# Kernel tuning notes

Hardware: AMD Instinct MI355X
Metric: run time of the kernel (lower is better)

## Reference

```python
"""Bidirectional hybrid encoder layer (Hymba-style parallel head groups).

One layer = one adaLN-modulated pre-RMSNorm mixer sub-layer whose mixing width is
split into two head groups reading the same normalised input:
  A) multi-scale centred pooling mixer (PoolFormer style, 4 channel groups, windows 2/4/8/16)
  B) bidirectional real-gated linear recurrent unit (Griffin RG-LRU) after a centred width-4
     depthwise convolution, one scan per direction with its own gates / decay, summed.
Each group has a SiLU gate path (Mamba-block widening); the gated group outputs are
concatenated and mapped by one output projection; residual add gated by adaLN; final RMSNorm.

Inputs:  x (BATCH, SEQ, D_MODEL) float32, c (BATCH, D_MODEL) float32, plus parameters.
Output:  (BATCH, SEQ, D_MODEL).
"""
import jax, jax.numpy as jnp
from jax import lax

D_MODEL = 2048
BATCH = 4
SEQ = 2048
DEPTH = 1

D_MIX = D_MODEL
W_POOL = D_MIX // 2
W_LRU = D_MIX - W_POOL
POOL_WINDOWS = (2, 4, 8, 16)
N_POOL_GROUPS = len(POOL_WINDOWS)
POOL_GROUP = W_POOL // N_POOL_GROUPS
N_LRU_HEADS = 4
LRU_HEAD = W_LRU // N_LRU_HEADS
N_DIR = 2
CONV_WIDTH = 4
LRU_C = 8.0
EPS = 1e-6


def rms_norm(x, g):
    xf = x.astype(jnp.float32)
    y = xf * lax.rsqrt(jnp.mean(xf * xf, axis=-1, keepdims=True) + EPS)
    return (y * g.astype(jnp.float32)).astype(x.dtype)


def pool_mixer(u, w_pool, b_pool, pool_scale):
    B, S, _ = u.shape
    uf = u.astype(jnp.float32)
    cs = jnp.concatenate([jnp.zeros((B, 1, W_POOL), jnp.float32), jnp.cumsum(uf, axis=1)], axis=1)
    t = jnp.arange(S)
    outs = []
    for g, w in enumerate(POOL_WINDOWS):
        lo = w // 2
        hi = w - lo - 1
        start = jnp.maximum(t - lo, 0)
        end = jnp.minimum(t + hi, S - 1) + 1
        csg = cs[..., g * POOL_GROUP:(g + 1) * POOL_GROUP]
        total = csg[:, end, :] - csg[:, start, :]
        cnt = (end - start).astype(jnp.float32)[None, :, None]
        outs.append(total / cnt - uf[..., g * POOL_GROUP:(g + 1) * POOL_GROUP])
    pooled = jnp.stack(outs, axis=2).astype(u.dtype)
    mixed = jnp.einsum('bsgp,gpq->bsgq', pooled, w_pool) + b_pool
    return mixed.reshape(B, S, W_POOL) * pool_scale


def centred_dwconv(u, conv_w, conv_b):
    S = u.shape[1]
    left = CONV_WIDTH // 2
    up = jnp.pad(u, ((0, 0), (left, CONV_WIDTH - left - 1), (0, 0)))
    out = conv_b
    for k in range(CONV_WIDTH):
        out = out + up[:, k:k + S, :] * conv_w[k]
    return out


def linear_scan(a, b, reverse):
    def combine(l, r):
        a_l, b_l = l
        a_r, b_r = r
        return a_l * a_r, a_r * b_l + b_r
    _, h = lax.associative_scan(combine, (a, b), axis=1, reverse=reverse)
    return h


def bidir_rg_lru(u, w_gate, b_gate, lru_lambda):
    B, S, _ = u.shape
    uh = u.reshape(B, S, N_LRU_HEADS, LRU_HEAD)
    gates = jnp.einsum('bshc,nhce->nbshe', uh, w_gate) + b_gate[:, None, None]
    gates = jax.nn.sigmoid(gates.astype(jnp.float32))
    r = gates[..., :LRU_HEAD].reshape(N_DIR, B, S, W_LRU)
    i = gates[..., LRU_HEAD:].reshape(N_DIR, B, S, W_LRU)
    log_a = -LRU_C * r * jax.nn.softplus(-lru_lambda.astype(jnp.float32))[:, None, None, :]
    a = jnp.exp(log_a)
    mult = jnp.sqrt(-jnp.expm1(2.0 * log_a))
    bx = mult * i * u.astype(jnp.float32)[None]
    h_f = linear_scan(a[0], bx[0], reverse=False)
    h_b = linear_scan(a[1], bx[1], reverse=True)
    return (h_f + h_b).astype(u.dtype)


def setup_inputs(seed: int = 0) -> dict:
    key = jax.random.key(seed)
    ks = jax.random.split(key, 24)
    f32 = jnp.float32
    nrm = lambda k, shape, s: jax.random.normal(k, shape, f32) * s
    a0 = jax.random.uniform(ks[14], (DEPTH, N_DIR, W_LRU), f32, 0.9, 0.999)
    p = a0 ** (1.0 / LRU_C)
    lru_lambda = jnp.log(p) - jnp.log1p(-p)
    return {
        "x": nrm(ks[0], (BATCH, SEQ, D_MODEL), 1.0),
        "c": nrm(ks[1], (BATCH, D_MODEL), 1.0),
        "norm_g": 1.0 + nrm(ks[2], (DEPTH, D_MODEL), 0.02),
        "w_ada": nrm(ks[3], (DEPTH, D_MODEL, 3 * D_MODEL), 0.5 * D_MODEL ** -0.5),
        "b_ada": nrm(ks[4], (DEPTH, 3 * D_MODEL), 0.02),
        "w_in": nrm(ks[5], (DEPTH, D_MODEL, 2 * D_MIX), D_MODEL ** -0.5),
        "b_in": nrm(ks[6], (DEPTH, 2 * D_MIX), 0.02),
        "w_pool": nrm(ks[7], (DEPTH, N_POOL_GROUPS, POOL_GROUP, POOL_GROUP), POOL_GROUP ** -0.5),
        "b_pool": nrm(ks[8], (DEPTH, N_POOL_GROUPS, POOL_GROUP), 0.02),
        "pool_scale": 1.0 + nrm(ks[9], (DEPTH, W_POOL), 0.1),
        "conv_w": nrm(ks[10], (DEPTH, CONV_WIDTH, W_LRU), CONV_WIDTH ** -0.5),
        "conv_b": nrm(ks[11], (DEPTH, W_LRU), 0.02),
        "w_gate": nrm(ks[12], (DEPTH, N_DIR, N_LRU_HEADS, LRU_HEAD, 2 * LRU_HEAD), LRU_HEAD ** -0.5),
        "b_gate": nrm(ks[13], (DEPTH, N_DIR, N_LRU_HEADS, 2 * LRU_HEAD), 0.02),
        "lru_lambda": lru_lambda,
        "out_norm_pool_g": 1.0 + nrm(ks[15], (DEPTH, W_POOL), 0.02),
        "out_norm_lru_g": 1.0 + nrm(ks[16], (DEPTH, W_LRU), 0.02),
        "w_out": nrm(ks[17], (DEPTH, D_MIX, D_MODEL), D_MIX ** -0.5),
        "b_out": nrm(ks[18], (DEPTH, D_MODEL), 0.02),
        "final_norm_g": 1.0 + nrm(ks[19], (D_MODEL,), 0.02),
    }


def reference(x, c, norm_g, w_ada, b_ada, w_in, b_in, w_pool, b_pool, pool_scale,
              conv_w, conv_b, w_gate, b_gate, lru_lambda, out_norm_pool_g, out_norm_lru_g,
              w_out, b_out, final_norm_g):
    c_act = jax.nn.silu(c)
    for l in range(DEPTH):
        mod = c_act @ w_ada[l] + b_ada[l]
        shift, scale, gate = jnp.split(mod, 3, axis=-1)
        h = rms_norm(x, norm_g[l]) * (1.0 + scale[:, None, :]) + shift[:, None, :]
        z = h @ w_in[l] + b_in[l]
        u_pool = z[..., :W_POOL]
        u_lru = z[..., W_POOL:D_MIX]
        g_pool = z[..., D_MIX:D_MIX + W_POOL]
        g_lru = z[..., D_MIX + W_POOL:]
        y_pool = pool_mixer(u_pool, w_pool[l], b_pool[l], pool_scale[l])
        y_lru = bidir_rg_lru(centred_dwconv(u_lru, conv_w[l], conv_b[l]),
                             w_gate[l], b_gate[l], lru_lambda[l])
        y_pool = rms_norm(y_pool, out_norm_pool_g[l]) * jax.nn.silu(g_pool)
        y_lru = rms_norm(y_lru, out_norm_lru_g[l]) * jax.nn.silu(g_lru)
        y = jnp.concatenate([y_pool, y_lru], axis=-1) @ w_out[l] + b_out[l]
        x = x + gate[:, None, :] * y
    return rms_norm(x, final_norm_g)
```

## Files before the change

kernel.hip:

```cpp
#include <hip/hip_runtime.h>
#include <hip/hip_cooperative_groups.h>
#include <cstdio>
#include <cstdint>
namespace cg = cooperative_groups;

#ifndef MK_N_LAUNCHES
#define MK_N_LAUNCHES 1
#endif
#ifndef PROBE_MASK
#define PROBE_MASK 256
#endif

namespace pg8 {
#define PG8_LAS __attribute__((address_space(3)))
typedef unsigned short bf16_t;
typedef short bf16x8 __attribute__((ext_vector_type(8)));
typedef float f32x4 __attribute__((ext_vector_type(4)));
typedef unsigned u32x4 __attribute__((ext_vector_type(4)));
typedef unsigned u32x2 __attribute__((ext_vector_type(2)));
constexpr int BM = 256, BK = 64, HALF = 128, HTB = HALF * BK * 2, STAGE_BYTES = 8 * HTB, NXCD = 8, WGM = 8;

__host__ __device__ __forceinline__ int lds_byte(int r, int c) { const int st = (r >> 4) * 2 + (c >> 5), rr = r & 15, cc = c & 31, ob = rr * 64 + cc * 2; return st * 1024 + (ob ^ (((ob >> 9) & 1) << 5)); }
__host__ __device__ __forceinline__ void stage_rc(int b, int& R, int& C) { const int st = b / 1024, sb = b % 1024, swz = sb ^ (((sb >> 9) & 1) << 5); R = (st >> 1) * 16 + swz / 64; C = (st & 1) * 32 + (swz % 64) / 2; }
__host__ __device__ __forceinline__ int perm32(int rho) { const int n = rho >> 4, i = rho & 15; return 8 * (i >> 2) + 4 * n + (i & 3); }
// ... 291 lines not shown
            PG8_BAR; PG8_WAIT_L(0); PG8_MMA(0, 1, At, B1); PG8_BAR;
            PG8_LDA(At, 1, 1); PG8_STAGE(PG8_SA(1, 0), a3, voffA);
            PG8_BAR; PG8_WAIT_L(0); PG8_MMA(1, 0, At, B0); PG8_BAR; PG8_SCHED;
            PG8_STAGE(PG8_SB(1, 1), b3 + hsB, voffB);
            PG8_WAIT_V(6); PG8_BAR; PG8_MMA(1, 1, At, B1); PG8_BAR;
            }
        }
        if constexpr (ALIGN_EPI) { if (wr == 0) PG8_BAR; }
        if constexpr (!Epi::AFTER_DRAIN) { E(acc, cur, wr, wc, fr, fq); S.done(cur); }
        if (!has_next) break;
#pragma unroll
        for (int a = 0; a < 2; ++a)
#pragma unroll
            for (int b = 0; b < 2; ++b)
#pragma unroll
                for (int m = 0; m < 4; ++m)
#pragma unroll
                    for (int n = 0; n < 2; ++n) acc[a][b][m][n] = (f32x4){0.f, 0.f, 0.f, 0.f};
        cur = nxt; cA = nA; cB = nB; ++ui;
        if constexpr (ALIGN_EPI) { if (wr == 1) PG8_BAR; }
    }
    PG8_WAIT_V(0);
    if constexpr (!ALIGN_EPI) { if (wr == 0) PG8_BAR; }
    PG8_BAR;
    if constexpr (Epi::AFTER_DRAIN) { E.fused(acc, cur, wr, wc, fr, fq, lds, wid, lane); S.done(cur); }
#undef PG8_APTR
#undef PG8_SA
#undef PG8_SB
#undef PG8_STAGE
#undef PG8_LDA
#undef PG8_LDB
#undef PG8_MMA
#undef PG8_WAIT_V
#undef PG8_WAIT_L
#undef PG8_BAR
#undef PG8_SCHED
}
}

constexpr int NWAVES = 8, NTHR = NWAVES * 64;
constexpr int DM = 2048, NB = 4, SEQ = 2048, MROWS = NB * SEQ;
constexpr int WP = 1024, WL = 1024, NZ = 4096;
constexpr int CHUNK = 128, NCHUNK = SEQ / CHUNK;
constexpr float EPS = 1e-6f;
constexpr int KC_MOD = 8;

constexpr size_t MiB = 1u << 20;
constexpr size_t WS_MODP = 1 * MiB;
constexpr size_t WS_GATE = 2 * MiB;
constexpr size_t WS_SLOT = 3 * MiB;
constexpr size_t WS_SP8 = 2 * MiB + 512 * 1024;
constexpr size_t WS_AGG = 4 * MiB;
constexpr size_t WS_WIN = 8 * MiB;
constexpr size_t WS_WOUT = 24 * MiB;
constexpr size_t WS_WGATE = 32 * MiB;
constexpr size_t WS_WPOOL = 34 * MiB;
constexpr size_t WS_H = 36 * MiB;
constexpr size_t WS_Z = 68 * MiB;
constexpr size_t WS_UC = 132 * MiB;
constexpr size_t WS_POOLED = 148 * MiB;
constexpr size_t WS_GT = 164 * MiB;
constexpr size_t WS_YP = 228 * MiB;
constexpr size_t WS_END = 244 * MiB;
constexpr size_t WS_HLF = WS_H, WS_HLB = WS_H + 16 * MiB, WS_PF = WS_GT + 32 * MiB, WS_PB = WS_WIN, WS_A2 = WS_GT;

constexpr int LDS_BYTES = 147456;

#define LAS __attribute__((address_space(3)))
typedef unsigned short bf16;
typedef float f32x4 __attribute__((ext_vector_type(4)));
typedef unsigned u32x4 __attribute__((ext_vector_type(4)));
typedef unsigned u32x2 __attribute__((ext_vector_type(2)));

__device__ __forceinline__ unsigned f2bf(float f) { unsigned u = __builtin_bit_cast(unsigned, f); return (u + 0x7fffu + ((u >> 16) & 1u)) >> 16; }
__device__ __forceinline__ unsigned pk2(float lo, float hi) { return pg8::cvt_pk_bf16(lo, hi); }
__device__ __forceinline__ float bflo(unsigned w) { return __builtin_bit_cast(float, w << 16); }
__device__ __forceinline__ float bfhi(unsigned w) { return __builtin_bit_cast(float, w & 0xffff0000u); }
__device__ __forceinline__ float bf1(bf16 h) { return __builtin_bit_cast(float, (unsigned)h << 16); }
__device__ __forceinline__ void unpack8(const u32x4 w, float (&f)[8]) { f[0] = bflo(w.x); f[1] = bfhi(w.x); f[2] = bflo(w.y); f[3] = bfhi(w.y); f[4] = bflo(w.z); f[5] = bfhi(w.z); f[6] = bflo(w.w); f[7] = bfhi(w.w); }
__device__ __forceinline__ u32x4 pack8(const float (&f)[8]) { u32x4 w; w.x = pk2(f[0], f[1]); w.y = pk2(f[2], f[3]); w.z = pk2(f[4], f[5]); w.w = pk2(f[6], f[7]); return w; }
__device__ __forceinline__ float wave_sum(float v) {
#pragma unroll
    for (int o = 1; o < 64; o <<= 1) v += __shfl_xor(v, o);
    return v;
}
__device__ __forceinline__ float sigmoidf_(float x) { return pg8::fsigmoid(x); }
__device__ __forceinline__ float siluf_(float x) { return x * pg8::fsigmoid(x); }

#define XB_TMO      128
#define XB_XCNT(j)  (256  + 64 * (j))
#define XB_XSUB(j)  (1280 + 64 * (j))
#define XB_XGEN(j)  (2304 + 64 * (j))
#define XB_TOP      3328
#define XB_TOPGEN   3392
#define XCD_BAR_WORDS 3456
#define XB_SPIN_CAP (1u << 18)
__device__ __forceinline__ unsigned xb_ld(unsigned* p)              { return __hip_atomic_load(p, __ATOMIC_RELAXED, __HIP_MEMORY_SCOPE_AGENT); }
__device__ __forceinline__ unsigned xb_add(unsigned* p, unsigned v) { return __hip_atomic_fetch_add(p, v, __ATOMIC_RELAXED, __HIP_MEMORY_SCOPE_AGENT); }
__device__ __forceinline__ unsigned xb_xcc_id() { return (unsigned)__builtin_amdgcn_s_getreg((3 << 11) | 20) & 0xFu; }
#define XB_SPIN(cond, bar) do { unsigned _sp = 0; while (cond) { __builtin_amdgcn_s_sleep(1); \
    if ((++_sp & 255u) == 0u) { if (xb_ld(&(bar)[XB_TMO])) break; if (_sp > XB_SPIN_CAP) { atomicAdd(&(bar)[XB_TMO], 1u); break; } } } } while (0)
struct XcdBarrier { unsigned* bar; unsigned x; volatile LAS unsigned* st; };
__device__ __forceinline__ XcdBarrier xcd_barrier_post(unsigned* bar, volatile LAS unsigned* st) {
    XcdBarrier b; b.bar = bar; b.x = xb_xcc_id(); b.st = st;
    if (threadIdx.x == 0) (void)xb_add(&bar[XB_XCNT(b.x)], 1u);
    return b;
}
__device__ __forceinline__ void xcd_barrier_complete(unsigned* bar, unsigned x, unsigned& nloc, unsigned& nx) {
    const unsigned G = gridDim.x * gridDim.y * gridDim.z;
    unsigned sum, cnt, mine, sp = 0u;
    for (;;) {
        sum = 0u; cnt = 0u; mine = 0u;
#pragma unroll
        for (unsigned j = 0; j < 16; ++j) { const unsigned c = xb_ld(&bar[XB_XCNT(j)]); sum += c; cnt += (c > 0u) ? 1u : 0u; mine = (j == x) ? c : mine; }
        if (sum == G) break;
        __builtin_amdgcn_s_sleep(1);
        if ((++sp & 255u) == 0u) { if (xb_ld(&bar[XB_TMO])) break; if (sp > XB_SPIN_CAP) { atomicAdd(&bar[XB_TMO], 1u); break; } }
    }
    nloc = mine > 0u ? mine : 1u; nx = cnt > 0u ? cnt : 1u;
}
__device__ __forceinline__ void xcd_barrier(const XcdBarrier& b) {
    asm volatile("s_waitcnt vmcnt(0)" ::: "memory");
    __syncthreads();
    if (threadIdx.x == 0) {
        unsigned* bar = b.bar;
        __builtin_amdgcn_s_waitcnt(0);
        unsigned nloc = b.st[0], nx = b.st[1];
        if (nloc == 0u) { xcd_barrier_complete(bar, b.x, nloc, nx); b.st[0] = nloc; b.st[1] = nx; }
        const unsigned old = xb_add(&bar[XB_XSUB(b.x)], 1u);
        const unsigned gen = old / nloc;
        if (old + 1u == (gen + 1u) * nloc) {
            __builtin_amdgcn_fence(__ATOMIC_RELEASE, "agent");
            asm volatile("s_waitcnt vmcnt(0)" ::: "memory");
            const unsigned og = xb_add(&bar[XB_TOP], 1u);
            const unsigned tg = og / nx;
            if (og + 1u == (tg + 1u) * nx) xb_add(&bar[XB_TOPGEN], 1u);
            else XB_SPIN(xb_ld(&bar[XB_TOPGEN]) == tg, bar);
            __builtin_amdgcn_fence(__ATOMIC_ACQUIRE, "agent");
            xb_add(&bar[XB_XGEN(b.x)], 1u);
            asm volatile("s_waitcnt vmcnt(0)" ::: "memory");
        } else {
            XB_SPIN(xb_ld(&bar[XB_XGEN(b.x)]) == gen, bar);
            __builtin_amdgcn_fence(__ATOMIC_ACQUIRE, "agent");
            asm volatile("s_waitcnt vmcnt(0)" ::: "memory");
        }
    }
    __syncthreads();
}

struct Args {
    const float* in[20]; float* out; unsigned char* ws; int ph_lo, ph_hi;
};

__device__ __forceinline__ void p0_transpose_item(const float* W, int K, int N, bf16* WT, int row_off, LAS float* scr, int item, int lane, bool gmap = false, float wscale = 1.f) {
    const int nblk = N / 32, kb = item / nblk, nb = item % nblk, k0 = 64 * kb, n0 = 32 * nb;
    float tv[32];
#pragma unroll
    for (int i = 0; i < 32; ++i) { const int kk = 2 * i + (lane >> 5); tv[i] = __builtin_nontemporal_load(W + (size_t)(k0 + kk) * N + n0 + (lane & 31)); }
#pragma unroll
    for (int i = 0; i < 32; ++i) { const int kk = 2 * i + (lane >> 5); scr[kk * 33 + (lane & 31)] = tv[i]; }
    asm volatile("s_waitcnt lgkmcnt(0)" ::: "memory");
    const int c = lane & 7;
#pragma unroll
    for (int j = 0; j < 4; ++j) { const int n = (lane >> 3) + 8 * j; const LAS float* s = scr + (8 * c) * 33 + n;
        u32x4 o; o.x = pk2(s[0 * 33] * wscale, s[1 * 33] * wscale); o.y = pk2(s[2 * 33] * wscale, s[3 * 33] * wscale); o.z = pk2(s[4 * 33] * wscale, s[5 * 33] * wscale); o.w = pk2(s[6 * 33] * wscale, s[7 * 33] * wscale);
        if (gmap) {
            const int e = n0 + n, g = e >> 8, ch = e & 255, k8 = k0 + 8 * c;
            *(u32x4*)(WT + (size_t)row_off * K + (size_t)((((g * 8 + (ch >> 5)) * 16 + (k8 >> 4)) * 64 + (ch & 31) + 32 * ((k8 >> 3) & 1)) * 8)) = o;
        } else *(u32x4*)(WT + (size_t)(row_off + n0 + n) * K + k0 + 8 * c) = o; }
    asm volatile("s_waitcnt lgkmcnt(0)" ::: "memory");
}

template <int W> __device__ __forceinline__ void pool_slide_item(const bf16* Z, bf16* POOLED, int gI, int tokoct, int v) {
    constexpr int LO = W / 2, HI = W - LO - 1, NR = W + 7;
    const int c0 = gI * 256 + v * 8, row0 = tokoct * 8, t0 = row0 & (SEQ - 1);
    const bf16* zp = Z + (size_t)(row0 - t0) * NZ + c0;
    u32x4 raw[NR];
#pragma unroll
    for (int k = 0; k < NR; ++k) { int tt = t0 - LO + k; tt = tt < 0 ? 0 : (tt > SEQ - 1 ? SEQ - 1 : tt); raw[k] = *(const u32x4*)(zp + (size_t)tt * NZ); }
    float S[8] = {0.f, 0.f, 0.f, 0.f, 0.f, 0.f, 0.f, 0.f}, f[8];
#pragma unroll
    for (int k = 0; k < W; ++k) { const int tt = t0 - LO + k; const float wgt = (tt >= 0 && tt < SEQ) ? 1.f : 0.f; unpack8(raw[k], f);
#pragma unroll
        for (int e = 0; e < 8; ++e) S[e] += wgt * f[e]; }
#pragma unroll
    for (int j = 0; j < 8; ++j) {
        const int t = t0 + j, st = (t - LO) < 0 ? 0 : (t - LO), en = ((t + HI) > (SEQ - 1) ? (SEQ - 1) : (t + HI)) + 1;
        const float inv = __builtin_amdgcn_rcpf((float)(en - st));
        float o[8]; unpack8(raw[j + LO], f);
#pragma unroll
        for (int e = 0; e < 8; ++e) o[e] = S[e] * inv - f[e];
        *(u32x4*)(POOLED + (size_t)(row0 + j) * WP + c0) = pack8(o);
        if (j < 7) {
            { const int tt = t0 - LO + j + W; const float wgt = (tt >= 0 && tt < SEQ) ? 1.f : 0.f; unpack8(raw[j + W], f);
#pragma unroll
              for (int e = 0; e < 8; ++e) S[e] += wgt * f[e]; }
            { const int tt = t0 - LO + j; const float wgt = (tt >= 0 && tt < SEQ) ? 1.f : 0.f; unpack8(raw[j], f);
#pragma unroll
              for (int e = 0; e < 8; ++e) S[e] -= wgt * f[e]; }
        }
    }
}

typedef float f32x16 __attribute__((ext_vector_type(16)));
typedef short bf16x8v __attribute__((ext_vector_type(8)));
template <int DIR> __device__ __forceinline__ void gate_dir(LAS unsigned char* lds, const bf16* WGT, const float* bgate, const float* sp8t, bf16* HL, bf16* PP, float* AGG,
                                                             int tid, int lane, int wv, int hd, int row0, int b, int chunk) {
    const int r = lane & 31, h = lane >> 5, c = 32 * wv + r, mi = DIR * 4 + hd;
    bf16x8v Bf[2][16];
#pragma unroll
    for (int g = 0; g < 2; ++g) { const bf16* wfr = WGT + (size_t)mi * 512 * 256 + (size_t)((g * 8 + wv) * 16) * 512 + lane * 8;
#pragma unroll
        for (int ks = 0; ks < 16; ++ks) Bf[g][ks] = *(const bf16x8v*)(wfr + ks * 512); }
    const float brs = bgate[mi * 512 + c] * -1.44269504f, bis = bgate[mi * 512 + 256 + c] * -1.44269504f, sp = sp8t[DIR * WL + hd * 256 + c];
    float Pc = 1.f, Hc = 0.f;
#pragma unroll 1
    for (int mi2 = 0; mi2 < 4; ++mi2) {
        int zi; asm volatile("v_mov_b32 %0, 0" : "=v"(zi));
        const int mt = DIR ? 3 - mi2 : mi2, arow = 32 * mt + r;
        f32x16 ar, ai;
#pragma unroll
        for (int q = 0; q < 16; ++q) { ar[q] = 0.f; ai[q] = 0.f; }
        LAS const unsigned char* abase = lds + arow * 528 + h * 16;
        const int hz = h + zi;
        unsigned short ub[16];
        { LAS const unsigned char* ubase = lds + (32 * mt + 4 * hz) * 528 + c * 2;
#pragma unroll
          for (int q = 0; q < 16; ++q) ub[q] = *(LAS const unsigned short*)(ubase + ((q & 3) + 8 * (q >> 2)) * 528); }
        bf16x8v Afc = *(LAS const bf16x8v*)(abase);
#pragma unroll
        for (int ks = 0; ks < 16; ++ks) { bf16x8v Afn = Afc;
            if (ks < 15) Afn = *(LAS const bf16x8v*)(abase + (ks + 1) * 32);
            ar = __builtin_amdgcn_mfma_f32_32x32x16_bf16(Afc, Bf[0][ks], ar, 0, 0, 0); ai = __builtin_amdgcn_mfma_f32_32x32x16_bf16(Afc, Bf[1][ks], ai, 0, 0, 0);
            Afc = Afn; }
        float av[16], bxv[16];
#pragma unroll
        for (int q = 0; q < 16; ++q) { const float u = bf1(ub[q]);
            const float dr = 1.f + __builtin_amdgcn_exp2f(fminf(ar[q] + brs, 60.f)), di = 1.f + __builtin_amdgcn_exp2f(fminf(ai[q] + bis, 60.f));
            const float inv = __builtin_amdgcn_rcpf(dr * di), rr = inv * di, ig = inv * dr;
            const float a = __builtin_amdgcn_exp2f(rr * sp), m2 = __builtin_fmaf(-a, a, 1.f);
            av[q] = a; bxv[q] = __builtin_amdgcn_sqrtf(m2) * ig * u; }
        float Pg[4], Hg[4], Pp[4], Hp[4], cinH[4], cinP[4];
#pragma unroll
        for (int g = 0; g < 4; ++g) { float P = 1.f, H = 0.f;
#pragma unroll
            for (int jj = 0; jj < 4; ++jj) { const int q = 4 * g + (DIR ? 3 - jj : jj); H = av[q] * H + bxv[q]; P *= av[q]; bxv[q] = H; av[q] = P; }
            Pg[g] = P; Hg[g] = H; Pp[g] = __shfl_xor(P, 32); Hp[g] = __shfl_xor(H, 32); }
#pragma unroll
        for (int gg = 0; gg < 4; ++gg) { const int g = DIR ? 3 - gg : gg;
            const float P0 = h ? Pp[g] : Pg[g], H0 = h ? Hp[g] : Hg[g], P1 = h ? Pg[g] : Pp[g], H1 = h ? Hg[g] : Hp[g];
            if (DIR == 0) { const float Hca = H0 + P0 * Hc, Pca = Pc * P0; cinH[g] = h ? Hca : Hc; cinP[g] = h ? Pca : Pc; Hc = H1 + P1 * Hca; Pc = Pca * P1; }
            else          { const float Hca = H1 + P1 * Hc, Pca = Pc * P1; cinH[g] = h ? Hc : Hca; cinP[g] = h ? Pc : Pca; Hc = H0 + P0 * Hca; Pc = Pca * P0; } }
        { unsigned short* hb = (unsigned short*)HL + (size_t)(row0 + 32 * mt) * WL + hd * 256; unsigned short* pb = (unsigned short*)PP + (size_t)(row0 + 32 * mt) * WL + hd * 256;
          const int loff = 4 * hz * WL + c;
          int zo; asm volatile("v_mov_b32 %0, 0" : "=v"(zo) : "v"(cinH[0]));
          LAS unsigned short* park = (LAS unsigned short*)(lds + 69632) + ((wv * 4 + mt) * 16) * 64 + lane + zo;
#pragma unroll
          for (int q = 0; q < 16; ++q) { const int tl = (q & 3) + 8 * (q >> 2); float ho = bxv[q] + av[q] * cinH[q >> 2]; const float po = av[q] * cinP[q >> 2];
              if (DIR == 1) ho += bf1(park[q * 64]);
              const unsigned w = pg8::cvt_pk_bf16(ho, po);
              if (DIR == 0) park[q * 64] = (unsigned short)(w & 0xffffu); else (hb + tl * WL)[loff] = (unsigned short)(w & 0xffffu);
              (pb + tl * WL)[loff] = (unsigned short)(w >> 16); } }
    }
    if (h == 0) { float* ag = AGG + (size_t)(((b * NCHUNK + chunk) * 2 + DIR) * 2) * WL + hd * 256 + c; ag[0] = Pc; ag[WL] = Hc; }
}
__device__ __forceinline__ void gate_item(LAS unsigned char* lds, const bf16* UC, const bf16* WGT, const float* bgate, const float* sp8t, bf16* HLF, bf16* HLB, bf16* PF, bf16* PB, float* AGG, int it) {
    int z; asm volatile("v_mov_b32 %0, 0" : "=v"(z));
    const int tid = (int)threadIdx.x + z, lane = tid & 63, wv = __builtin_amdgcn_readfirstlane(tid >> 6);
    const int tile = it >> 2, hd = it & 3, row0 = tile * 128, b = row0 / SEQ, chunk = (row0 % SEQ) / CHUNK;
    __syncthreads();
#pragma unroll
    for (int i = 0; i < 8; ++i) { const int id = tid + NTHR * i, row = id >> 5, kc = id & 31;
        const u32x4 v = *(const u32x4*)(UC + (size_t)(row0 + row) * WL + hd * 256 + kc * 8);
        *(LAS u32x4*)(lds + row * 528 + (kc << 4)) = v; }
    __syncthreads();
    gate_dir<0>(lds, WGT, bgate, sp8t, HLF, PF, AGG, tid, lane, wv, hd, row0, b, chunk);
    gate_dir<1>(lds, WGT, bgate, sp8t, HLF, PB, AGG, tid, lane, wv, hd, row0, b, chunk);
}

__global__ void __launch_bounds__(NTHR, 2) fwd_kernel(Args args) {
    extern __shared__ __attribute__((aligned(16))) unsigned char lds_raw[];
    LAS unsigned char* lds = (LAS unsigned char*)lds_raw;
    cg::grid_group grid = cg::this_grid();
    const int tid0 = threadIdx.x, wave = __builtin_amdgcn_readfirstlane(tid0 >> 6);
#define PH_IDS int _z; asm volatile("v_mov_b32 %0, 0" : "=v"(_z)); const int tid = (int)threadIdx.x + _z, lane = tid & 63; (void)lane; (void)tid;
    const int G = gridDim.x, blk = blockIdx.x;
    const int gw = blk * NWAVES + wave, NGW = G * NWAVES;
    unsigned char* ws = args.ws;
    const float* x = args.in[0]; const float* cvec = args.in[1]; const float* norm_g = args.in[2]; const float* w_ada = args.in[3]; const float* b_ada = args.in[4];
    const float* w_in = args.in[5]; const float* b_in = args.in[6]; const float* w_pool = args.in[7]; const float* b_pool = args.in[8]; const float* pool_scale = args.in[9];
    const float* conv_w = args.in[10]; const float* conv_b = args.in[11]; const float* w_gate = args.in[12]; const float* b_gate = args.in[13]; const float* lru_lambda = args.in[14];
    const float* onp_g = args.in[15]; const float* onl_g = args.in[16]; const float* w_out = args.in[17]; const float* b_out = args.in[18]; const float* fin_g = args.in[19];
    float* out = args.out;
    float* MODP = (float*)(ws + WS_MODP); float* GATE = (float*)(ws + WS_GATE); float* AGG = (float*)(ws + WS_AGG);
    bf16* WIN_T = (bf16*)(ws + WS_WIN); bf16* WOUT_T = (bf16*)(ws + WS_WOUT); bf16* WGATE_T = (bf16*)(ws + WS_WGATE); bf16* WPOOL_T = (bf16*)(ws + WS_WPOOL);
    bf16* HB = (bf16*)(ws + WS_H); bf16* Z = (bf16*)(ws + WS_Z); bf16* UC = (bf16*)(ws + WS_UC); bf16* POOLED = (bf16*)(ws + WS_POOLED);
    bf16* GT = (bf16*)(ws + WS_GT); bf16* YP = (bf16*)(ws + WS_YP);
    bf16* HLF = (bf16*)(ws + WS_HLF); bf16* HLB = (bf16*)(ws + WS_HLB); bf16* PF = (bf16*)(ws + WS_PF); bf16* PB = (bf16*)(ws + WS_PB); bf16* A2 = (bf16*)(ws + WS_A2);

    const int lo = args.ph_lo, hi = args.ph_hi;
#define IN(k) (lo <= (k) && (k) < hi)
#define SEAM(k) do { if (IN(k) && IN((k) + 1)) xcd_barrier(bar); } while (0)
    volatile LAS unsigned* MISC = (volatile LAS unsigned*)(lds + LDS_BYTES - 256);
    if (tid0 < 32) MISC[tid0] = 0u;
    __syncthreads();
    XcdBarrier bar; bar.bar = (unsigned*)ws; bar.x = 0; bar.st = MISC;
    if (hi - lo > 1) bar = xcd_barrier_post((unsigned*)ws, MISC);
    if (lo > 1000) grid.sync();

    if (IN(0)) {
        PH_IDS
        if (blk < 24 * KC_MOD) {
            const int cc = blk % 24, kc = blk / 24, kb = kc * 256 + wave * 32, col = cc * 256 + lane * 4;
            float cs[NB];
#pragma unroll
            for (int b = 0; b < NB; ++b) cs[b] = siluf_(cvec[b * DM + kb + (lane & 31)]);
            f32x4 acc[NB];
#pragma unroll
            for (int b = 0; b < NB; ++b) acc[b] = (f32x4){0.f, 0.f, 0.f, 0.f};
            const float* wp = w_ada + (size_t)kb * (3 * DM) + col;
#pragma unroll 16
            for (int i = 0; i < 32; ++i) { const f32x4 wv = __builtin_nontemporal_load((const f32x4*)(wp + (size_t)i * (3 * DM)));
#pragma unroll
                for (int b = 0; b < NB; ++b) { const float s = __shfl(cs[b], i); acc[b] += wv * s; } }
            LAS float* red = (LAS float*)lds;
#pragma unroll
            for (int b = 0; b < NB; ++b) *(LAS f32x4*)(red + (wave * NB + b) * 256 + lane * 4) = acc[b];
            __syncthreads();
#pragma unroll
            for (int e = 0; e < 2; ++e) { const int o = tid * 2 + e, b = o >> 8, cl = o & 255; float s = 0.f;
#pragma unroll
                for (int w = 0; w < NWAVES; ++w) s += red[(w * NB + b) * 256 + cl];
                MODP[(size_t)(kc * NB + b) * (3 * DM) + cc * 256 + cl] = s; }
            __syncthreads();
        }
        LAS float* scr = (LAS float*)(lds + wave * 16384);
        constexpr int I_IN = (DM / 64) * (NZ / 32), I_G1 = (256 / 64) * (512 / 32), I_P1 = (256 / 64) * (256 / 32);
        constexpr int NITEMS = I_IN + 8 * I_G1 + 4 * I_P1;
        const int nmod = (G > 24 * KC_MOD) ? 24 * KC_MOD : G;
        const int nvb = nmod + (G - nmod) * 3;
        const int nv = (blk < nmod) ? 1 : 3, v0 = (blk < nmod) ? blk : nmod + (blk - nmod) * 3;
        for (int vi = 0; vi < nv; ++vi)
            for (int it = (v0 + vi) * NWAVES + wave; it < NITEMS; it += nvb * NWAVES) {
                int r = it;
                if (r < I_IN) { p0_transpose_item(w_in, DM, NZ, WIN_T, 0, scr, r, lane); continue; } r -= I_IN;
                if (r < 8 * I_G1) { const int mi = r / I_G1; p0_transpose_item(w_gate + (size_t)mi * 256 * 512, 256, 512, WGATE_T, mi * 512, scr, r % I_G1, lane, true, -1.44269504f); continue; } r -= 8 * I_G1;
                { const int mi = r / I_P1; p0_transpose_item(w_pool + (size_t)mi * 256 * 256, 256, 256, WPOOL_T, mi * 256, scr, r % I_P1, lane); }
            }
    }
    SEAM(0);

    if (IN(1)) {
        PH_IDS
        if (blk == 0) for (int i = tid; i < 2 * WL; i += NTHR) ((float*)(ws + WS_SP8))[i] = (-8.f * 1.44269504f) * log1pf(__expf(-lru_lambda[i]));
        LAS float* cA = (LAS float*)lds; LAS float* cB = cA + DM;
        for (int rb = blk; rb < MROWS / 32; rb += G) {
            const int b = rb / (SEQ / 32);
            __syncthreads();
            { const int c0 = tid * 4; f32x4 sh = *(const f32x4*)(b_ada + c0), sc = *(const f32x4*)(b_ada + DM + c0);
#pragma unroll
              for (int kc = 0; kc < KC_MOD; ++kc) { sh += *(const f32x4*)(MODP + (size_t)(kc * NB + b) * (3 * DM) + c0); sc += *(const f32x4*)(MODP + (size_t)(kc * NB + b) * (3 * DM) + DM + c0); }
              const f32x4 ng = *(const f32x4*)(norm_g + c0);
              *(LAS f32x4*)(cA + c0) = ng * (sc + 1.f); *(LAS f32x4*)(cB + c0) = sh; }
            if (tid < 32) { const int idx = rb * 32 + tid, bb = idx / DM, cl = idx % DM; float s = b_ada[2 * DM + cl];
#pragma unroll
                for (int kc = 0; kc < KC_MOD; ++kc) s += MODP[(size_t)(kc * NB + bb) * (3 * DM) + 2 * DM + cl];
                GATE[idx] = s; }
            __syncthreads();
#pragma unroll 1
            for (int q = 0; q < 4; q += 2) {
                const int row = rb * 32 + wave * 4 + q;
                const f32x4* xr = (const f32x4*)(x + (size_t)row * DM) + lane;
                f32x4 v[2][8]; float s[2] = {0.f, 0.f};
#pragma unroll
                for (int r2 = 0; r2 < 2; ++r2)
#pragma unroll
                    for (int j = 0; j < 8; ++j) v[r2][j] = __builtin_nontemporal_load(xr + r2 * (DM / 4) + 64 * j);
#pragma unroll
                for (int r2 = 0; r2 < 2; ++r2) {
#pragma unroll
                    for (int j = 0; j < 8; ++j) s[r2] += (v[r2][j].x * v[r2][j].x + v[r2][j].y * v[r2][j].y) + (v[r2][j].z * v[r2][j].z + v[r2][j].w * v[r2][j].w);
                    const float rstd = rsqrtf(wave_sum(s[r2]) * (1.f / DM) + EPS);
                    u32x2* o8 = (u32x2*)(HB + (size_t)(row + r2) * DM) + lane;
#pragma unroll
                    for (int j = 0; j < 8; ++j) { const int c0 = (64 * j + lane) * 4; const f32x4 a = *(const LAS f32x4*)(cA + c0), bb = *(const LAS f32x4*)(cB + c0);
                        const f32x4 h = v[r2][j] * rstd * a + bb; u32x2 w; w.x = pk2(h.x, h.y); w.y = pk2(h.z, h.w); o8[64 * j] = w; }
                }
            }
        }
    }
    SEAM(1);

    if (IN(2)) {
        PH_IDS
        pg8::Gemm g{HB, WIN_T, MROWS, NZ, DM, DM, 0, 0}; pg8::StaticOrder S; S.init(MROWS, NZ, G, blk);
        pg8::EpiBf16 E{Z, NZ, b_in, nullptr};
        pg8::gemm_phase<pg8::EpiBf16, pg8::StaticOrder, true, true>(lds, g, S, E);
    }
    SEAM(2);

    if (IN(3)) {
        PH_IDS
        const int NT = G * NTHR, gtid = blk * NTHR + tid;
        for (int idx = gtid; idx < 4 * (MROWS / 8) * 32; idx += NT) {
            const int gI = idx >> 15, tokoct = (idx >> 5) & (MROWS / 8 - 1), v = idx & 31;
            if (gI == 0) pool_slide_item<2>(Z, POOLED, 0, tokoct, v);
            else if (gI == 1) pool_slide_item<4>(Z, POOLED, 1, tokoct, v);
            else if (gI == 2) pool_slide_item<8>(Z, POOLED, 2, tokoct, v);
            else pool_slide_item<16>(Z, POOLED, 3, tokoct, v);
        }
        for (int idx = gtid; idx < (MROWS / 8) * 128; idx += NT) {
            const int tokoct = idx >> 7, v = idx & 127, c0 = v * 8, row0 = tokoct * 8, t0 = row0 & (SEQ - 1);
            const bf16* zp = Z + (size_t)(row0 - t0) * NZ + WP + c0;
            u32x4 raw[11];
#pragma unroll
            for (int k = 0; k < 11; ++k) { int tt = t0 - 2 + k; tt = tt < 0 ? 0 : (tt > SEQ - 1 ? SEQ - 1 : tt); raw[k] = *(const u32x4*)(zp + (size_t)tt * NZ); }
            float cw[4][8], acc[8][8], f[8];
#pragma unroll
            for (int k = 0; k < 4; ++k) { const f32x4 w0 = *(const f32x4*)(conv_w + k * WL + c0), w1 = *(const f32x4*)(conv_w + k * WL + c0 + 4);
                cw[k][0] = w0.x; cw[k][1] = w0.y; cw[k][2] = w0.z; cw[k][3] = w0.w; cw[k][4] = w1.x; cw[k][5] = w1.y; cw[k][6] = w1.z; cw[k][7] = w1.w; }
            { const f32x4 b0 = *(const f32x4*)(conv_b + c0), b1 = *(const f32x4*)(conv_b + c0 + 4);
#pragma unroll
              for (int j = 0; j < 8; ++j) { acc[j][0] = b0.x; acc[j][1] = b0.y; acc[j][2] = b0.z; acc[j][3] = b0.w; acc[j][4] = b1.x; acc[j][5] = b1.y; acc[j][6] = b1.z; acc[j][7] = b1.w; } }
#pragma unroll
            for (int r = 0; r < 11; ++r) { const int tt = t0 - 2 + r; const float wgt = (tt >= 0 && tt < SEQ) ? 1.f : 0.f; unpack8(raw[r], f);
#pragma unroll
                for (int e = 0; e < 8; ++e) f[e] *= wgt;
#pragma unroll
                for (int k = 0; k < 4; ++k) { const int j = r - k; if (j >= 0 && j < 8) {
#pragma unroll
                    for (int e = 0; e < 8; ++e) acc[j][e] += cw[k][e] * f[e]; } } }
#pragma unroll
            for (int j = 0; j < 8; ++j) *(u32x4*)(UC + (size_t)(row0 + j) * WL + c0) = pack8(acc[j]);
        }
    }
    SEAM(3);

    if (IN(4)) {
        PH_IDS
        static_assert(CHUNK == 128, "the gate phase scans 128-token chunks");
        for (int it = blk; it < (MROWS / 128) * 4; it += G) gate_item(lds, UC, WGATE_T, b_gate, (const float*)(ws + WS_SP8), HLF, HLB, PF, PB, AGG, it);
        __syncthreads();
        { pg8::Gemm g{POOLED, WPOOL_T, MROWS, WP, 256, WP, 0, 3}; pg8::StaticOrder S; S.init(MROWS, WP, G, (blk + G / 2) % G);
          pg8::EpiBf16 E{YP, WP, b_pool, pool_scale};
          pg8::gemm_phase<pg8::EpiBf16, pg8::StaticOrder, true, true>(lds, g, S, E); }
        {
            constexpr int I_OUT = (DM / 64) * (DM / 32), NPOOL = (MROWS / 256) * (WP / 256);
            const int cpool = (blk + G / 2) % G; const bool has_idle = G > NPOOL;
            if (!has_idle || cpool >= NPOOL) {
                const int rank = has_idle ? cpool - NPOOL : blk, cnt = has_idle ? G - NPOOL : G;
                LAS float* scr = (LAS float*)(lds + wave * 16384);
                int z3; asm volatile("v_mov_b32 %0, 0" : "=v"(z3)); const int ln3 = ((int)threadIdx.x + z3) & 63;
                for (int it = rank * NWAVES + wave; it < I_OUT; it += cnt * NWAVES) p0_transpose_item(w_out, DM, DM, WOUT_T, 0, scr, it, ln3);
            }
        }
    }
    SEAM(4);

    if (IN(5)) {
        PH_IDS
        LAS float* cHf = (LAS float*)lds; LAS float* cHb = cHf + WL;
        for (int rb = blk; rb < MROWS / 32; rb += G) {
            const int b = rb / (SEQ / 32), chunk = (rb % (SEQ / 32)) / (CHUNK / 32);
            __syncthreads();
#pragma unroll 1
            for (int dir = 0; dir < 2; ++dir) {
                float pv[2][NCHUNK], hv[2][NCHUNK];
                const float* agb = AGG + (size_t)(b * NCHUNK * 4 + dir * 2) * WL + tid;
#pragma unroll
                for (int qi = 0; qi < 2; ++qi)
#pragma unroll
                    for (int jj = 0; jj < NCHUNK; ++jj) { pv[qi][jj] = agb[(size_t)jj * 4 * WL + qi * NTHR]; hv[qi][jj] = agb[(size_t)jj * 4 * WL + WL + qi * NTHR]; }
#pragma unroll
                for (int qi = 0; qi < 2; ++qi) { float Hf = 0.f, Hb = 0.f;
#pragma unroll
                    for (int jj = 0; jj < NCHUNK; ++jj) Hf = (jj < chunk) ? (hv[qi][jj] + pv[qi][jj] * Hf) : Hf;
#pragma unroll
                    for (int jj = NCHUNK - 1; jj >= 0; --jj) Hb = (jj > chunk) ? (hv[qi][jj] + pv[qi][jj] * Hb) : Hb;
                    (dir ? cHb : cHf)[tid + qi * NTHR] = dir ? Hb : Hf; }
            }
            __syncthreads();
#pragma unroll 1
            for (int q = 0; q < 4; ++q) {
                const int row = rb * 32 + wave * 4 + q;
                { float y[2][8]; float ss = 0.f;
#pragma unroll
                  for (int j = 0; j < 2; ++j) { const int c0 = (j * 64 + lane) * 8; unpack8(*(const u32x4*)(YP + (size_t)row * WP + c0), y[j]);
#pragma unroll
                      for (int e = 0; e < 8; ++e) ss += y[j][e] * y[j][e]; }
                  const float rstd = rsqrtf(wave_sum(ss) * (1.f / WP) + EPS);
#pragma unroll
                  for (int j = 0; j < 2; ++j) { const int c0 = (j * 64 + lane) * 8; float gp[8], o[8]; unpack8(*(const u32x4*)(Z + (size_t)row * NZ + 2048 + c0), gp);
                      const f32x4 g0 = *(const f32x4*)(onp_g + c0), g1 = *(const f32x4*)(onp_g + c0 + 4); const float gg[8] = {g0.x, g0.y, g0.z, g0.w, g1.x, g1.y, g1.z, g1.w};
#pragma unroll
                      for (int e = 0; e < 8; ++e) o[e] = y[j][e] * rstd * gg[e] * siluf_(gp[e]);
                      *(u32x4*)(A2 + (size_t)row * DM + c0) = pack8(o); } }
                { float y[2][8]; float ss = 0.f;
#pragma unroll
                  for (int j = 0; j < 2; ++j) { const int c0 = (j * 64 + lane) * 8; float hf[8], hb[8], pf[8], pb[8];
                      unpack8(*(const u32x4*)(HLF + (size_t)row * WL + c0), hf);
#pragma unroll
                      for (int e = 0; e < 8; ++e) hb[e] = 0.f;
                      unpack8(*(const u32x4*)(PF + (size_t)row * WL + c0), pf); unpack8(*(const u32x4*)(PB + (size_t)row * WL + c0), pb);
#pragma unroll
                      for (int e = 0; e < 8; ++e) { const float v = hf[e] + hb[e] + pf[e] * cHf[c0 + e] + pb[e] * cHb[c0 + e]; y[j][e] = v; ss += v * v; } }
                  const float rstd = rsqrtf(wave_sum(ss) * (1.f / WL) + EPS);
#pragma unroll
                  for (int j = 0; j < 2; ++j) { const int c0 = (j * 64 + lane) * 8; float gp[8], o[8]; unpack8(*(const u32x4*)(Z + (size_t)row * NZ + 3072 + c0), gp);
                      const f32x4 g0 = *(const f32x4*)(onl_g + c0), g1 = *(const f32x4*)(onl_g + c0 + 4); const float gg[8] = {g0.x, g0.y, g0.z, g0.w, g1.x, g1.y, g1.z, g1.w};
#pragma unroll
                      for (int e = 0; e < 8; ++e) o[e] = y[j][e] * rstd * gg[e] * siluf_(gp[e]);
                      *(u32x4*)(A2 + (size_t)row * DM + WP + c0) = pack8(o); } }
            }
        }
    }
    SEAM(5);

    const bool fuse_norm = (G == (MROWS / 256) * (DM / 256));
    if (IN(6)) {
        PH_IDS
        pg8::Gemm g{A2, WOUT_T, MROWS, DM, DM, DM, 0, 0}; pg8::StaticOrder S; S.init(MROWS, DM, G, blk);
        if (fuse_norm) {
            pg8::EpiResidNorm E{out, x, GATE, b_out, fin_g, DM, SEQ, (float*)(ws + WS_SLOT), (unsigned*)ws + 4096, DM / 256, EPS, MROWS};
            pg8::gemm_phase<pg8::EpiResidNorm, pg8::StaticOrder, false, true>(lds, g, S, E);
        } else {
            pg8::EpiResid E{out, x, GATE, b_out, DM, SEQ};
            pg8::gemm_phase<pg8::EpiResid, pg8::StaticOrder, false, true>(lds, g, S, E);
        }
    }
    if (!fuse_norm) SEAM(6);

    if (IN(7) && !fuse_norm) {
        PH_IDS
        for (int row = gw; row < MROWS; row += NGW) {
            f32x4* xr = (f32x4*)(out + (size_t)row * DM) + lane;
            f32x4 v[8]; float s = 0.f;
#pragma unroll
            for (int j = 0; j < 8; ++j) { v[j] = xr[64 * j]; s += (v[j].x * v[j].x + v[j].y * v[j].y) + (v[j].z * v[j].z + v[j].w * v[j].w); }
            const float rstd = rsqrtf(wave_sum(s) * (1.f / DM) + EPS);
#pragma unroll
            for (int j = 0; j < 8; ++j) { const f32x4 gg = *((const f32x4*)fin_g + 64 * j + lane); xr[64 * j] = v[j] * rstd * gg; }
        }
    }
#undef IN
#undef SEAM
}

extern "C" void kernel_launch(void* const* d_in, const int* in_sizes, int n_in, void* d_out, int out_size, void* d_ws, size_t ws_size, hipStream_t stream) {
    static int grid = 0;
    if (grid == 0) {
        if (n_in != 20 || out_size != MROWS * DM || ws_size < WS_END) { fprintf(stderr, "kernel_launch: unexpected shapes (n_in %d out %d ws %zu)\n", n_in, out_size, ws_size); grid = -1; return; }
        int dev = 0, cus = 0, per_cu = 0;
        if (hipGetDevice(&dev) != hipSuccess || hipDeviceGetAttribute(&cus, hipDeviceAttributeMultiprocessorCount, dev) != hipSuccess) { grid = -1; return; }
        if (hipFuncSetAttribute((const void*)fwd_kernel, hipFuncAttributeMaxDynamicSharedMemorySize, LDS_BYTES) != hipSuccess) { fprintf(stderr, "kernel_launch: hipFuncSetAttribute failed\n"); grid = -1; return; }
        if (hipOccupancyMaxActiveBlocksPerMultiprocessor(&per_cu, (const void*)fwd_kernel, NTHR, LDS_BYTES) != hipSuccess || per_cu < 1) { fprintf(stderr, "kernel_launch: occupancy query says %d\n", per_cu); per_cu = 1; }
        (void)hipGetLastError();
        grid = cus * 1;
        fprintf(stderr, "kernel_launch: grid %d (cus %d, per_cu %d)\n", grid, cus, per_cu);
    }
    if (grid < 0) return;
    if (hipMemsetAsync(d_ws, 0, 65536, stream) != hipSuccess) { fprintf(stderr, "kernel_launch: memset failed\n"); return; }
    Args a{};
    for (int i = 0; i < 20; ++i) a.in[i] = (const float*)d_in[i];
    a.out = (float*)d_out; a.ws = (unsigned char*)d_ws;
    constexpr int NPH = 8;
#if MK_N_LAUNCHES == 1
    a.ph_lo = 0; a.ph_hi = NPH;
    void* kargs[] = {&a};
    hipError_t e = hipLaunchCooperativeKernel((const void*)fwd_kernel, dim3(grid), dim3(NTHR), kargs, LDS_BYTES, stream);
    if (e != hipSuccess) fprintf(stderr, "cooperative launch failed: %s (grid %d)\n", hipGetErrorString(e), grid);
#else
    for (int p = 0; p < NPH; ++p) {
        const int reps = ((PROBE_MASK >> p) & 1) ? 2 : 1;
        for (int r = 0; r < reps; ++r) {
            a.ph_lo = p; a.ph_hi = p + 1;
            void* kargs[] = {&a};
            hipError_t e = hipLaunchCooperativeKernel((const void*)fwd_kernel, dim3(grid), dim3(NTHR), kargs, LDS_BYTES, stream);
            if (e != hipSuccess) { fprintf(stderr, "launch %d failed: %s\n", p, hipGetErrorString(e)); break; }
        }
    }
#endif
}
```

Measured before the change: 359.0 us.

## Fuse pooling and depthwise conv into gate and pool MFMA items, drop phase 3

Removes the separate phase that materialised POOLED and UC in global memory. The depthwise conv now runs directly inside the gate item while it loads the tile into LDS. A new pool_item computes the sliding-window pooled tile in LDS and immediately multiplies it with a fragment-layout pool weight via MFMA, replacing the generic pool GEMM. This saves a grid barrier and two global round-trips. In exchange it recomputes halo rows per tile, serialises the w_out transpose after the pool work, and writes YP with scattered 16-bit stores.

```diff
diff --git a/kernel.hip b/kernel.hip
--- a/kernel.hip
+++ b/kernel.hip
@@ -467,7 +467,7 @@
     const float* in[20]; float* out; unsigned char* ws; int ph_lo, ph_hi;
 };
 
-__device__ __forceinline__ void p0_transpose_item(const float* W, int K, int N, bf16* WT, int row_off, LAS float* scr, int item, int lane, bool gmap = false, float wscale = 1.f) {
+__device__ __forceinline__ void p0_transpose_item(const float* W, int K, int N, bf16* WT, int row_off, LAS float* scr, int item, int lane, bool gmap = false, float wscale = 1.f, bool pmap = false) {
     const int nblk = N / 32, kb = item / nblk, nb = item % nblk, k0 = 64 * kb, n0 = 32 * nb;
     float tv[32];
 #pragma unroll
@@ -482,6 +482,9 @@
         if (gmap) {
             const int e = n0 + n, g = e >> 8, ch = e & 255, k8 = k0 + 8 * c;
             *(u32x4*)(WT + (size_t)row_off * K + (size_t)((((g * 8 + (ch >> 5)) * 16 + (k8 >> 4)) * 64 + (ch & 31) + 32 * ((k8 >> 3) & 1)) * 8)) = o;
+        } else if (pmap) {
+            const int e = n0 + n, k8 = k0 + 8 * c;
+            *(u32x4*)(WT + (size_t)row_off * K + (size_t)((((e >> 5) * 16 + (k8 >> 4)) * 64 + (e & 31) + 32 * ((k8 >> 3) & 1)) * 8)) = o;
         } else *(u32x4*)(WT + (size_t)(row_off + n0 + n) * K + k0 + 8 * c) = o; }
     asm volatile("s_waitcnt lgkmcnt(0)" ::: "memory");
 }
@@ -538,16 +541,16 @@
         for (int q = 0; q < 16; ++q) { ar[q] = 0.f; ai[q] = 0.f; }
         LAS const unsigned char* abase = lds + arow * 528 + h * 16;
         const int hz = h + zi;
-        unsigned short ub[16];
-        { LAS const unsigned char* ubase = lds + (32 * mt + 4 * hz) * 528 + c * 2;
-#pragma unroll
-          for (int q = 0; q < 16; ++q) ub[q] = *(LAS const unsigned short*)(ubase + ((q & 3) + 8 * (q >> 2)) * 528); }
         bf16x8v Afc = *(LAS const bf16x8v*)(abase);
 #pragma unroll
         for (int ks = 0; ks < 16; ++ks) { bf16x8v Afn = Afc;
             if (ks < 15) Afn = *(LAS const bf16x8v*)(abase + (ks + 1) * 32);
             ar = __builtin_amdgcn_mfma_f32_32x32x16_bf16(Afc, Bf[0][ks], ar, 0, 0, 0); ai = __builtin_amdgcn_mfma_f32_32x32x16_bf16(Afc, Bf[1][ks], ai, 0, 0, 0);
             Afc = Afn; }
+        unsigned short ub[16];
+        { LAS const unsigned char* ubase = lds + (32 * mt + 4 * hz) * 528 + c * 2;
+#pragma unroll
+          for (int q = 0; q < 16; ++q) ub[q] = *(LAS const unsigned short*)(ubase + ((q & 3) + 8 * (q >> 2)) * 528); }
         float av[16], bxv[16];
 #pragma unroll
         for (int q = 0; q < 16; ++q) { const float u = bf1(ub[q]);
@@ -579,18 +582,96 @@
     }
     if (h == 0) { float* ag = AGG + (size_t)(((b * NCHUNK + chunk) * 2 + DIR) * 2) * WL + hd * 256 + c; ag[0] = Pc; ag[WL] = Hc; }
 }
-__device__ __forceinline__ void gate_item(LAS unsigned char* lds, const bf16* UC, const bf16* WGT, const float* bgate, const float* sp8t, bf16* HLF, bf16* HLB, bf16* PF, bf16* PB, float* AGG, int it) {
+__device__ __forceinline__ void gate_item(LAS unsigned char* lds, const bf16* Zu, const float* conv_w, const float* conv_b, const bf16* WGT, const float* bgate, const float* sp8t, bf16* HLF, bf16* HLB, bf16* PF, bf16* PB, float* AGG, int it) {
     int z; asm volatile("v_mov_b32 %0, 0" : "=v"(z));
     const int tid = (int)threadIdx.x + z, lane = tid & 63, wv = __builtin_amdgcn_readfirstlane(tid >> 6);
     const int tile = it >> 2, hd = it & 3, row0 = tile * 128, b = row0 / SEQ, chunk = (row0 % SEQ) / CHUNK;
     __syncthreads();
-#pragma unroll
-    for (int i = 0; i < 8; ++i) { const int id = tid + NTHR * i, row = id >> 5, kc = id & 31;
-        const u32x4 v = *(const u32x4*)(UC + (size_t)(row0 + row) * WL + hd * 256 + kc * 8);
-        *(LAS u32x4*)(lds + row * 528 + (kc << 4)) = v; }
+    {
+        const int t0 = row0 % SEQ;
+#pragma unroll 2
+        for (int i = 0; i < 8; ++i) { const int id = tid + NTHR * i, row = id >> 5, kc = id & 31, t = t0 + row, c0 = hd * 256 + kc * 8;
+            const bf16* zp = Zu + (size_t)(row0 - t0) * NZ + c0;
+            u32x4 raw[4];
+#pragma unroll
+            for (int k = 0; k < 4; ++k) { int tt = t + k - 2; tt = tt < 0 ? 0 : (tt > SEQ - 1 ? SEQ - 1 : tt); raw[k] = *(const u32x4*)(zp + (size_t)tt * NZ); }
+            float a8[8], f[8];
+            { const f32x4 b0 = *(const f32x4*)(conv_b + c0), b1 = *(const f32x4*)(conv_b + c0 + 4); a8[0] = b0.x; a8[1] = b0.y; a8[2] = b0.z; a8[3] = b0.w; a8[4] = b1.x; a8[5] = b1.y; a8[6] = b1.z; a8[7] = b1.w; }
+#pragma unroll
+            for (int k = 0; k < 4; ++k) { const int tt = t + k - 2; const float wgt = (tt >= 0 && tt < SEQ) ? 1.f : 0.f; unpack8(raw[k], f);
+                const f32x4 w0 = *(const f32x4*)(conv_w + k * WL + c0) * wgt, w1 = *(const f32x4*)(conv_w + k * WL + c0 + 4) * wgt;
+                a8[0] += w0.x * f[0]; a8[1] += w0.y * f[1]; a8[2] += w0.z * f[2]; a8[3] += w0.w * f[3]; a8[4] += w1.x * f[4]; a8[5] += w1.y * f[5]; a8[6] += w1.z * f[6]; a8[7] += w1.w * f[7]; }
+            *(LAS u32x4*)(lds + row * 528 + (kc << 4)) = pack8(a8); }
+    }
     __syncthreads();
     gate_dir<0>(lds, WGT, bgate, sp8t, HLF, PF, AGG, tid, lane, wv, hd, row0, b, chunk);
     gate_dir<1>(lds, WGT, bgate, sp8t, HLF, PB, AGG, tid, lane, wv, hd, row0, b, chunk);
+}
+
+template <int W> __device__ __forceinline__ void pooled_tile_to_lds(const bf16* Zg, LAS unsigned char* lds, int row0, int t0, int tid) {
+    constexpr int LO = W / 2, HI = W - LO - 1, TOK = 4, NR = W + TOK - 1;
+#pragma unroll 1
+    for (int itx = 0; itx < 2; ++itx) {
+        const int id = tid + NTHR * itx, tloc0 = (id >> 5) * TOK, v = id & 31, t = t0 + tloc0;
+        const bf16* zp = Zg + (size_t)(row0 - t0) * NZ + v * 8;
+        u32x4 raw[NR];
+#pragma unroll
+        for (int k = 0; k < NR; ++k) { int tt = t - LO + k; tt = tt < 0 ? 0 : (tt > SEQ - 1 ? SEQ - 1 : tt); raw[k] = *(const u32x4*)(zp + (size_t)tt * NZ); }
+        float S[8] = {0.f, 0.f, 0.f, 0.f, 0.f, 0.f, 0.f, 0.f}, f[8];
+#pragma unroll
+        for (int k = 0; k < W; ++k) { const int tt = t - LO + k; const float wgt = (tt >= 0 && tt < SEQ) ? 1.f : 0.f; unpack8(raw[k], f);
+#pragma unroll
+            for (int e = 0; e < 8; ++e) S[e] += wgt * f[e]; }
+#pragma unroll
+        for (int j = 0; j < TOK; ++j) {
+            const int tj = t + j, st = (tj - LO) < 0 ? 0 : (tj - LO), en = ((tj + HI) > (SEQ - 1) ? (SEQ - 1) : (tj + HI)) + 1;
+            const float inv = __builtin_amdgcn_rcpf((float)(en - st));
+            float o[8]; unpack8(raw[j + LO], f);
+#pragma unroll
+            for (int e = 0; e < 8; ++e) o[e] = S[e] * inv - f[e];
+            *(LAS u32x4*)(lds + (tloc0 + j) * 528 + (v << 4)) = pack8(o);
+            if (j < TOK - 1) {
+                { const int tt = t - LO + j + W; const float wgt = (tt >= 0 && tt < SEQ) ? 1.f : 0.f; unpack8(raw[j + W], f);
+#pragma unroll
+                  for (int e = 0; e < 8; ++e) S[e] += wgt * f[e]; }
+                { const int tt = t - LO + j; const float wgt = (tt >= 0 && tt < SEQ) ? 1.f : 0.f; unpack8(raw[j], f);
+#pragma unroll
+                  for (int e = 0; e < 8; ++e) S[e] -= wgt * f[e]; }
+            }
+        }
+    }
+}
+__device__ __forceinline__ void pool_item(LAS unsigned char* lds, const bf16* Z, const bf16* WPF, const float* b_pool, const float* pool_scale, bf16* YP, int it) {
+    int z; asm volatile("v_mov_b32 %0, 0" : "=v"(z));
+    const int tid = (int)threadIdx.x + z, lane = tid & 63, wv = __builtin_amdgcn_readfirstlane(tid >> 6), r = lane & 31, h = lane >> 5, c = 32 * wv + r;
+    const int tile = it >> 2, g = it & 3, row0 = tile * 128, t0 = row0 % SEQ;
+    __syncthreads();
+    if (g == 0) pooled_tile_to_lds<2>(Z, lds, row0, t0, tid);
+    else if (g == 1) pooled_tile_to_lds<4>(Z + 256, lds, row0, t0, tid);
+    else if (g == 2) pooled_tile_to_lds<8>(Z + 512, lds, row0, t0, tid);
+    else pooled_tile_to_lds<16>(Z + 768, lds, row0, t0, tid);
+    bf16x8v Bf[16];
+    { int zb; asm volatile("v_mov_b32 %0, 0" : "=v"(zb));
+      const bf16* wfr = WPF + (size_t)g * 65536 + (size_t)(wv * 16) * 512 + (lane + zb) * 8;
+#pragma unroll
+      for (int ks = 0; ks < 16; ++ks) Bf[ks] = *(const bf16x8v*)(wfr + ks * 512); }
+    const float bq = b_pool[g * 256 + c], sq = pool_scale[g * 256 + c];
+    __syncthreads();
+    unsigned short* yb = (unsigned short*)YP + (size_t)row0 * WP + g * 256;
+    const int loff = 4 * h * WP + c;
+#pragma unroll 1
+    for (int mt = 0; mt < 4; ++mt) {
+        f32x16 acc;
+#pragma unroll
+        for (int q = 0; q < 16; ++q) acc[q] = 0.f;
+        LAS const unsigned char* abase = lds + (32 * mt + r) * 528 + h * 16;
+#pragma unroll
+        for (int ks = 0; ks < 16; ++ks) acc = __builtin_amdgcn_mfma_f32_32x32x16_bf16(*(LAS const bf16x8v*)(abase + ks * 32), Bf[ks], acc, 0, 0, 0);
+#pragma unroll
+        for (int q = 0; q < 16; q += 2) { const int tl = (q & 3) + 8 * (q >> 2);
+            const unsigned w = pg8::cvt_pk_bf16((acc[q] + bq) * sq, (acc[q + 1] + bq) * sq);
+            (yb + (size_t)(32 * mt + tl) * WP)[loff] = (unsigned short)(w & 0xffffu); (yb + (size_t)(32 * mt + tl + 1) * WP)[loff] = (unsigned short)(w >> 16); }
+    }
 }
 
 __global__ void __launch_bounds__(NTHR, 2) fwd_kernel(Args args) {
@@ -660,7 +741,7 @@
                 int r = it;
                 if (r < I_IN) { p0_transpose_item(w_in, DM, NZ, WIN_T, 0, scr, r, lane); continue; } r -= I_IN;
                 if (r < 8 * I_G1) { const int mi = r / I_G1; p0_transpose_item(w_gate + (size_t)mi * 256 * 512, 256, 512, WGATE_T, mi * 512, scr, r % I_G1, lane, true, -1.44269504f); continue; } r -= 8 * I_G1;
-                { const int mi = r / I_P1; p0_transpose_item(w_pool + (size_t)mi * 256 * 256, 256, 256, WPOOL_T, mi * 256, scr, r % I_P1, lane); }
+                { const int mi = r / I_P1; p0_transpose_item(w_pool + (size_t)mi * 256 * 256, 256, 256, WPOOL_T, mi * 256, scr, r % I_P1, lane, false, 1.f, true); }
             }
     }
     SEAM(0);
@@ -714,60 +795,19 @@
     }
     SEAM(2);
 
-    if (IN(3)) {
-        PH_IDS
-        const int NT = G * NTHR, gtid = blk * NTHR + tid;
-        for (int idx = gtid; idx < 4 * (MROWS / 8) * 32; idx += NT) {
-            const int gI = idx >> 15, tokoct = (idx >> 5) & (MROWS / 8 - 1), v = idx & 31;
-            if (gI == 0) pool_slide_item<2>(Z, POOLED, 0, tokoct, v);
-            else if (gI == 1) pool_slide_item<4>(Z, POOLED, 1, tokoct, v);
-            else if (gI == 2) pool_slide_item<8>(Z, POOLED, 2, tokoct, v);
-            else pool_slide_item<16>(Z, POOLED, 3, tokoct, v);
-        }
-        for (int idx = gtid; idx < (MROWS / 8) * 128; idx += NT) {
-            const int tokoct = idx >> 7, v = idx & 127, c0 = v * 8, row0 = tokoct * 8, t0 = row0 & (SEQ - 1);
-            const bf16* zp = Z + (size_t)(row0 - t0) * NZ + WP + c0;
-            u32x4 raw[11];
-#pragma unroll
-            for (int k = 0; k < 11; ++k) { int tt = t0 - 2 + k; tt = tt < 0 ? 0 : (tt > SEQ - 1 ? SEQ - 1 : tt); raw[k] = *(const u32x4*)(zp + (size_t)tt * NZ); }
-            float cw[4][8], acc[8][8], f[8];
-#pragma unroll
-            for (int k = 0; k < 4; ++k) { const f32x4 w0 = *(const f32x4*)(conv_w + k * WL + c0), w1 = *(const f32x4*)(conv_w + k * WL + c0 + 4);
-                cw[k][0] = w0.x; cw[k][1] = w0.y; cw[k][2] = w0.z; cw[k][3] = w0.w; cw[k][4] = w1.x; cw[k][5] = w1.y; cw[k][6] = w1.z; cw[k][7] = w1.w; }
-            { const f32x4 b0 = *(const f32x4*)(conv_b + c0), b1 = *(const f32x4*)(conv_b + c0 + 4);
-#pragma unroll
-              for (int j = 0; j < 8; ++j) { acc[j][0] = b0.x; acc[j][1] = b0.y; acc[j][2] = b0.z; acc[j][3] = b0.w; acc[j][4] = b1.x; acc[j][5] = b1.y; acc[j][6] = b1.z; acc[j][7] = b1.w; } }
-#pragma unroll
-            for (int r = 0; r < 11; ++r) { const int tt = t0 - 2 + r; const float wgt = (tt >= 0 && tt < SEQ) ? 1.f : 0.f; unpack8(raw[r], f);
-#pragma unroll
-                for (int e = 0; e < 8; ++e) f[e] *= wgt;
-#pragma unroll
-                for (int k = 0; k < 4; ++k) { const int j = r - k; if (j >= 0 && j < 8) {
-#pragma unroll
-                    for (int e = 0; e < 8; ++e) acc[j][e] += cw[k][e] * f[e]; } } }
-#pragma unroll
-            for (int j = 0; j < 8; ++j) *(u32x4*)(UC + (size_t)(row0 + j) * WL + c0) = pack8(acc[j]);
-        }
-    }
-    SEAM(3);
 
     if (IN(4)) {
         PH_IDS
         static_assert(CHUNK == 128, "the gate phase scans 128-token chunks");
-        for (int it = blk; it < (MROWS / 128) * 4; it += G) gate_item(lds, UC, WGATE_T, b_gate, (const float*)(ws + WS_SP8), HLF, HLB, PF, PB, AGG, it);
+        for (int it = blk; it < (MROWS / 128) * 4; it += G) gate_item(lds, Z + WP, conv_w, conv_b, WGATE_T, b_gate, (const float*)(ws + WS_SP8), HLF, HLB, PF, PB, AGG, it);
         __syncthreads();
-        { pg8::Gemm g{POOLED, WPOOL_T, MROWS, WP, 256, WP, 0, 3}; pg8::StaticOrder S; S.init(MROWS, WP, G, (blk + G / 2) % G);
-          pg8::EpiBf16 E{YP, WP, b_pool, pool_scale};
-          pg8::gemm_phase<pg8::EpiBf16, pg8::StaticOrder, true, true>(lds, g, S, E); }
+        for (int it = blk; it < (MROWS / 128) * 4; it += G) pool_item(lds, Z, WPOOL_T, b_pool, pool_scale, YP, it);
+        __syncthreads();
         {
-            constexpr int I_OUT = (DM / 64) * (DM / 32), NPOOL = (MROWS / 256) * (WP / 256);
-            const int cpool = (blk + G / 2) % G; const bool has_idle = G > NPOOL;
-            if (!has_idle || cpool >= NPOOL) {
-                const int rank = has_idle ? cpool - NPOOL : blk, cnt = has_idle ? G - NPOOL : G;
-                LAS float* scr = (LAS float*)(lds + wave * 16384);
-                int z3; asm volatile("v_mov_b32 %0, 0" : "=v"(z3)); const int ln3 = ((int)threadIdx.x + z3) & 63;
-                for (int it = rank * NWAVES + wave; it < I_OUT; it += cnt * NWAVES) p0_transpose_item(w_out, DM, DM, WOUT_T, 0, scr, it, ln3);
-            }
+            constexpr int I_OUT = (DM / 64) * (DM / 32);
+            LAS float* scr = (LAS float*)(lds + wave * 16384);
+            int z3; asm volatile("v_mov_b32 %0, 0" : "=v"(z3)); const int ln3 = ((int)threadIdx.x + z3) & 63;
+            for (int it = blk * NWAVES + wave; it < I_OUT; it += G * NWAVES) p0_transpose_item(w_out, DM, DM, WOUT_T, 0, scr, it, ln3);
         }
     }
     SEAM(4);
```

New measurement: 351.0 us. 1.02x faster.
